# Optimization experiments

Hardware: AMD Instinct MI355X
Metric: run time of the kernel (lower is better)

The kernel has to match this reference:

```python
import math
import jax
import jax.numpy as jnp
from jax import lax

D_MODEL = 2048
BATCH = 2
SEQ = 4096
DEPTH = 4

GRID_W = 64
CTX_LEN = 256
N_MIXERS = 3
N_LAYERS_A = (DEPTH + 2) // N_MIXERS
N_LAYERS_B = (DEPTH + 1) // N_MIXERS
N_LAYERS_C = DEPTH // N_MIXERS
N_MOD = 9
D_FF = 5632
RMS_EPS = 1e-6
NEG_INF = -1e30
CHUNK = 128
A_WIDTH = D_MODEL
A_GROUPS = 16
A_GROUP_DIM = A_WIDTH // A_GROUPS
N_HEADS = 16
HEAD_DIM = D_MODEL // N_HEADS
WIN_H = 8
WIN_W = 16
C_WIDTH = D_MODEL
C_GROUP = 16
C_GROUPS = C_WIDTH // C_GROUP
C_STATE = 64
DT_MIN = 1e-3
DT_MAX = 1e-1


def _rms_norm(x, gain):
    xf = x.astype(jnp.float32)
    xf = xf * lax.rsqrt(jnp.mean(xf * xf, axis=-1, keepdims=True) + RMS_EPS)
    return (xf * gain.astype(jnp.float32)).astype(x.dtype)


def _adaln(cond, w, b):
    m = jax.nn.silu(cond) @ w + b
    return m.reshape(cond.shape[0], N_MOD, D_MODEL)


def _sublayer_in(h, gain, mod, s):
    shift = mod[:, 3 * s, None, :]
    scale = mod[:, 3 * s + 1, None, :]
    return _rms_norm(h, gain) * (1.0 + scale) + shift


def _sublayer_gate(mod, s):
    return mod[:, 3 * s + 2, None, :]


def _swiglu(x, w_gu, w_down):
    g, u = jnp.split(x @ w_gu, 2, axis=-1)
    return (jax.nn.silu(g) * u) @ w_down


def _chunk_gmlp(x, w_in, v_gain, w_s, b_s, w_out):
    bsz, length, _ = x.shape
    u, v = jnp.split(jax.nn.gelu(x @ w_in), 2, axis=-1)
    v = _rms_norm(v, v_gain).reshape(bsz, length // CHUNK, CHUNK, A_GROUPS, A_GROUP_DIM)
    s = jnp.einsum("gpq,bnqgc->bnpgc", w_s, v) + b_s.T[None, None, :, :, None]
    return (u * s.reshape(bsz, length, A_WIDTH)) @ w_out


def _nat_project(h, w_qkv, q_gain, k_gain):
    bsz, length, _ = h.shape
    qkv = (h @ w_qkv).reshape(bsz, length, 3, N_HEADS, HEAD_DIM)
    return _rms_norm(qkv[:, :, 0], q_gain), _rms_norm(qkv[:, :, 1], k_gain), qkv[:, :, 2]


def _neighbourhood_attention(h, hc, w_qkv, q_gain, k_gain, rpb, w_out, ctx_out):
    bsz, length, _ = h.shape
    rows = length // GRID_W
    kh = min(WIN_H, rows)
    scale = HEAD_DIM ** -0.5
    q, k, v = _nat_project(h, w_qkv, q_gain, k_gain)
    qc, kc, vc = _nat_project(hc, w_qkv, q_gain, k_gain)
    grid = (bsz, rows, GRID_W, N_HEADS, HEAD_DIM)
    q, k, v = q.reshape(grid), k.reshape(grid), v.reshape(grid)
    qcol = jnp.arange(GRID_W)[:, None]
    kcol = jnp.arange(GRID_W)[None, :]
    cstart = jnp.clip(qcol - WIN_W // 2, 0, GRID_W - WIN_W)
    col_valid = (kcol >= cstart) & (kcol < cstart + WIN_W)
    dc_idx = jnp.clip(kcol - qcol, 1 - WIN_W, WIN_W - 1) + (WIN_W - 1)
    n_win = kh * GRID_W

    def row_block(r):
        rstart = jnp.clip(r - kh // 2, 0, rows - kh)
        q_r = lax.dynamic_index_in_dim(q, r, axis=1, keepdims=False)
        k_r = lax.dynamic_slice_in_dim(k, rstart, kh, axis=1)
        v_r = lax.dynamic_slice_in_dim(v, rstart, kh, axis=1)
        dr_idx = rstart + jnp.arange(kh) - r + (WIN_H - 1)
        bias = rpb[:, dr_idx[None, :, None], dc_idx[:, None, :]]
        s_win = jnp.einsum("bqhd,bjkhd->bhqjk", q_r, k_r, preferred_element_type=jnp.float32) * scale
        s_win = jnp.where(col_valid[:, None, :], s_win + bias, NEG_INF)
        s_ctx = jnp.einsum("bqhd,bchd->bhqc", q_r, kc, preferred_element_type=jnp.float32) * scale
        p = jax.nn.softmax(jnp.concatenate([s_win.reshape(bsz, N_HEADS, GRID_W, n_win), s_ctx], axis=-1), axis=-1)
        p_win = p[..., :n_win].reshape(bsz, N_HEADS, GRID_W, kh, GRID_W).astype(v.dtype)
        p_ctx = p[..., n_win:].astype(vc.dtype)
        return jnp.einsum("bhqjk,bjkhd->bqhd", p_win, v_r) + jnp.einsum("bhqc,bchd->bqhd", p_ctx, vc)

    o = lax.map(row_block, jnp.arange(rows))
    y = jnp.moveaxis(o, 0, 1).reshape(bsz, length, D_MODEL) @ w_out
    y_ctx = None
    if ctx_out:
        s = jnp.einsum("bqhd,bkhd->bhqk", qc, kc, preferred_element_type=jnp.float32) * scale
        p = jax.nn.softmax(s, axis=-1).astype(vc.dtype)
        y_ctx = jnp.einsum("bhqk,bkhd->bqhd", p, vc).reshape(bsz, hc.shape[1], D_MODEL) @ w_out
    return y, y_ctx


def _ssm_combine(e1, e2):
    a1, b1 = e1
    a2, b2 = e2
    return a1 * a2, a2 * b1 + b2


def _s5_direction(u, uc, a_re, a_im, log_dt, b_re, b_im, c_re, c_im, reverse, ctx_out):
    f32 = jnp.float32
    lam = lax.complex(a_re.astype(f32), a_im.astype(f32))
    dt = jnp.exp(log_dt.astype(f32))[:, None]
    a_bar = jnp.exp(lam * dt)
    b_bar = ((a_bar - 1.0) / lam)[..., None] * lax.complex(b_re.astype(f32), b_im.astype(f32))
    b_bar_re, b_bar_im = jnp.real(b_bar), jnp.imag(b_bar)
    c_re32, c_im32 = c_re.astype(f32), c_im.astype(f32)

    def drive(w):
        wg = w.astype(f32).reshape(w.shape[0], w.shape[1], C_GROUPS, C_GROUP)
        return lax.complex(jnp.einsum("gpc,blgc->blgp", b_bar_re, wg),
                           jnp.einsum("gpc,blgc->blgp", b_bar_im, wg))

    def scan(bu):
        a = jnp.broadcast_to(a_bar, (1,) + bu.shape[1:])
        return lax.associative_scan(_ssm_combine, (a, bu), reverse=reverse, axis=1)[1]

    def readout(hs):
        y = (jnp.einsum("gcp,blgp->blgc", c_re32, jnp.real(hs))
             - jnp.einsum("gcp,blgp->blgc", c_im32, jnp.imag(hs)))
        return y.reshape(hs.shape[0], hs.shape[1], C_WIDTH)

    hs_ctx = scan(drive(uc))
    h0 = hs_ctx[:, 0] if reverse else hs_ctx[:, -1]
    start = -1 if reverse else 0
    bu = drive(u).at[:, start].add(a_bar * h0)
    y = readout(scan(bu))
    y_ctx = readout(hs_ctx) if ctx_out else None
    return y, y_ctx


def _glu(y, w_glu):
    a, g = jnp.split(jax.nn.gelu(y) @ w_glu, 2, axis=-1)
    return a * jax.nn.sigmoid(g)


def _s5_mixer(h, hc, w_in, a_re, a_im, log_dt, b_re, b_im, c_re, c_im, d_skip, w_glu, ctx_out):
    u = h @ w_in
    uc = hc @ w_in
    y = d_skip * u.astype(jnp.float32)
    y_ctx = d_skip * uc.astype(jnp.float32) if ctx_out else None
    for di, rev in enumerate((False, True)):
        yd, yd_ctx = _s5_direction(u, uc, a_re[di], a_im[di], log_dt[di], b_re[di], b_im[di],
                                   c_re[di], c_im[di], rev, ctx_out)
        y = y + yd
        if ctx_out:
            y_ctx = y_ctx + yd_ctx
    out_ctx = _glu(y_ctx, w_glu) if ctx_out else None
    return _glu(y, w_glu), out_ctx


def setup_inputs(seed: int = 0) -> dict:
    key = jax.random.key(seed)
    ks = iter(jax.random.split(key, 40))
    f32 = jnp.float32

    def nrm(shape, s):
        return jax.random.normal(next(ks), shape, f32) * s

    D = D_MODEL
    n_idx = jnp.arange(C_STATE, dtype=f32)
    return {
        "x": nrm((BATCH, SEQ, D), 1.0),
        "c": nrm((BATCH, D), 1.0),
        "ctx": nrm((BATCH, CTX_LEN, D), 1.0),
        "c_ctx": nrm((D,), 1.0),
        "w_ada": nrm((DEPTH, D, N_MOD * D), 0.5 * D ** -0.5),
        "b_ada": nrm((DEPTH, N_MOD * D), 0.02),
        "norm_g": 1.0 + nrm((DEPTH, 3, D), 0.02),
        "ffn_w_gu": nrm((DEPTH, 2, D, 2 * D_FF), D ** -0.5),
        "ffn_w_down": nrm((DEPTH, 2, D_FF, D), D_FF ** -0.5),
        "a_w_in": nrm((N_LAYERS_A, D, 2 * A_WIDTH), D ** -0.5),
        "a_v_gain": 1.0 + nrm((N_LAYERS_A, A_WIDTH), 0.02),
        "a_w_s": nrm((N_LAYERS_A, A_GROUPS, CHUNK, CHUNK), CHUNK ** -0.5),
        "a_b_s": nrm((N_LAYERS_A, A_GROUPS, CHUNK), 0.02),
        "a_w_out": nrm((N_LAYERS_A, A_WIDTH, D), A_WIDTH ** -0.5),
        "b_w_qkv": nrm((N_LAYERS_B, D, 3 * D), D ** -0.5),
        "b_q_gain": 1.0 + nrm((N_LAYERS_B, HEAD_DIM), 0.02),
        "b_k_gain": 1.0 + nrm((N_LAYERS_B, HEAD_DIM), 0.02),
        "b_rpb": nrm((N_LAYERS_B, N_HEADS, 2 * WIN_H - 1, 2 * WIN_W - 1), 0.02),
        "b_w_out": nrm((N_LAYERS_B, D, D), D ** -0.5),
        "c_w_in": nrm((N_LAYERS_C, D, C_WIDTH), D ** -0.5),
        "c_a_re": -0.5 + nrm((N_LAYERS_C, 2, C_GROUPS, C_STATE), 0.01),
        "c_a_im": math.pi * n_idx + nrm((N_LAYERS_C, 2, C_GROUPS, C_STATE), 0.01),
        "c_log_dt": jax.random.uniform(next(ks), (N_LAYERS_C, 2, C_GROUPS), f32,
                                       minval=math.log(DT_MIN), maxval=math.log(DT_MAX)),
        "c_b_re": nrm((N_LAYERS_C, 2, C_GROUPS, C_STATE, C_GROUP), (2 * C_GROUP) ** -0.5),
        "c_b_im": nrm((N_LAYERS_C, 2, C_GROUPS, C_STATE, C_GROUP), (2 * C_GROUP) ** -0.5),
        "c_c_re": nrm((N_LAYERS_C, 2, C_GROUPS, C_GROUP, C_STATE), (2 * C_STATE) ** -0.5),
        "c_c_im": nrm((N_LAYERS_C, 2, C_GROUPS, C_GROUP, C_STATE), (2 * C_STATE) ** -0.5),
        "c_d": nrm((N_LAYERS_C, C_WIDTH), 1.0),
        "c_w_glu": nrm((N_LAYERS_C, C_WIDTH, 2 * D), C_WIDTH ** -0.5),
    }


def reference(x, c, ctx, c_ctx, w_ada, b_ada, norm_g, ffn_w_gu, ffn_w_down,
              a_w_in, a_v_gain, a_w_s, a_b_s, a_w_out,
              b_w_qkv, b_q_gain, b_k_gain, b_rpb, b_w_out,
              c_w_in, c_a_re, c_a_im, c_log_dt, c_b_re, c_b_im, c_c_re, c_c_im, c_d, c_w_glu):
    h, hc = x, ctx
    for i in range(DEPTH):
        kind = i % N_MIXERS
        j = i // N_MIXERS
        last = i == DEPTH - 1
        ctx_in = (not last) or kind != 0
        ctx_out = not last
        mod = _adaln(c, w_ada[i], b_ada[i])
        mod_c = _adaln(c_ctx[None], w_ada[i], b_ada[i])

        h = h + 0.5 * _sublayer_gate(mod, 0) * _swiglu(_sublayer_in(h, norm_g[i, 0], mod, 0),
                                                       ffn_w_gu[i, 0], ffn_w_down[i, 0])
        if ctx_in:
            hc = hc + 0.5 * _sublayer_gate(mod_c, 0) * _swiglu(_sublayer_in(hc, norm_g[i, 0], mod_c, 0),
                                                               ffn_w_gu[i, 0], ffn_w_down[i, 0])
        xin = _sublayer_in(h, norm_g[i, 1], mod, 1)
        if kind == 0:
            y = _chunk_gmlp(xin, a_w_in[j], a_v_gain[j], a_w_s[j], a_b_s[j], a_w_out[j])
            y_c = None
            if ctx_out:
                xin_c = _sublayer_in(hc, norm_g[i, 1], mod_c, 1)
                y_c = _chunk_gmlp(xin_c, a_w_in[j], a_v_gain[j], a_w_s[j], a_b_s[j], a_w_out[j])
        elif kind == 1:
            xin_c = _sublayer_in(hc, norm_g[i, 1], mod_c, 1)
            y, y_c = _neighbourhood_attention(xin, xin_c, b_w_qkv[j], b_q_gain[j], b_k_gain[j],
                                              b_rpb[j], b_w_out[j], ctx_out)
        else:
            xin_c = _sublayer_in(hc, norm_g[i, 1], mod_c, 1)
            y, y_c = _s5_mixer(xin, xin_c, c_w_in[j], c_a_re[j], c_a_im[j], c_log_dt[j],
                               c_b_re[j], c_b_im[j], c_c_re[j], c_c_im[j], c_d[j], c_w_glu[j], ctx_out)
        h = h + _sublayer_gate(mod, 1) * y
        h = h + 0.5 * _sublayer_gate(mod, 2) * _swiglu(_sublayer_in(h, norm_g[i, 2], mod, 2),
                                                       ffn_w_gu[i, 1], ffn_w_down[i, 1])
        if ctx_out:
            hc = hc + _sublayer_gate(mod_c, 1) * y_c
            hc = hc + 0.5 * _sublayer_gate(mod_c, 2) * _swiglu(_sublayer_in(hc, norm_g[i, 2], mod_c, 2),
                                                               ffn_w_gu[i, 1], ffn_w_down[i, 1])
    return h
```

## Files before the change

### kernel.hip

```cpp
#include <hip/hip_runtime.h>
#include <cstdio>
#include <cstdint>
namespace pg8 {
#define PG8_LAS __attribute__((address_space(3)))
typedef unsigned short bf16_t;
typedef short bf16x8 __attribute__((ext_vector_type(8)));
typedef float f32x4 __attribute__((ext_vector_type(4)));
typedef unsigned u32x4 __attribute__((ext_vector_type(4)));
constexpr int BM = 256, BK = 64, HALF = 128, HTB = HALF * BK * 2  , STAGE_BYTES = 8 * HTB, NXCD = 8, WGM = 8;

__host__ __device__ __forceinline__ int lds_byte(int r, int c) { const int st = (r >> 4) * 2 + (c >> 5), rr = r & 15, cc = c & 31, ob = rr * 64 + cc * 2; return st * 1024 + (ob ^ (((ob >> 9) & 1) << 5)); }
__host__ __device__ __forceinline__ void stage_rc(int b, int& R, int& C) { const int st = b / 1024, sb = b % 1024, swz = sb ^ (((sb >> 9) & 1) << 5); R = (st >> 1) * 16 + swz / 64; C = (st & 1) * 32 + (swz % 64) / 2; }
__host__ __device__ __forceinline__ int perm32(int rho) { const int n = rho >> 4, i = rho & 15; return 8 * (i >> 2) + 4 * n + (i & 3); }

struct Unit { int pm, pn, kt0, nkt, part; };
struct Gemm { const bf16_t* A; const bf16_t* Bt; int M, N, K; };

struct StaticOrder {
    int nM, nN, nwg, G, c, nkt;
    __host__ __device__ void init(int M, int N, int K, int G_, int c_) { nM = M / BM; nN = N / BM; nwg = nM * nN; G = G_; c = c_; nkt = K / BK; }
    __host__ __device__ bool next(int i, Unit& u) const {
        const long L = (long)i * G + c; if (L >= nwg) return false;
        int wgid = (int)L; { const int q = nwg / NXCD, r = nwg % NXCD, xcd = wgid % NXCD, off = wgid / NXCD; wgid = (xcd < r ? xcd * (q + 1) : r * (q + 1) + (xcd - r) * q) + off; }
        const int nig = WGM * nN, gid = wgid / nig, fm = gid * WGM, gsz = (nM - fm) < WGM ? (nM - fm) : WGM;
// ... 267 lines not shown
}

__device__ __forceinline__ void xcd_barrier(const XcdBarrier& b) {
    asm volatile("s_waitcnt vmcnt(0)" ::: "memory");
    __syncthreads();
    if (threadIdx.x == 0) {
        unsigned* bar = b.bar;
        __builtin_amdgcn_s_waitcnt(0);
        unsigned nloc = b.st[0], nx = b.st[1];
        if (nloc == 0u) { xcd_barrier_complete(bar, b.x, nloc, nx); b.st[0] = nloc; b.st[1] = nx; }
        const unsigned old = xb_add(&bar[XB_XSUB(b.x)], 1u);
        const unsigned gen = old / nloc;
        if (old + 1u == (gen + 1u) * nloc) {
            __builtin_amdgcn_fence(__ATOMIC_RELEASE, "agent");
            asm volatile("s_waitcnt vmcnt(0)" ::: "memory");
            const unsigned og = xb_add(&bar[XB_TOP], 1u);
            const unsigned tg = og / nx;
            if (og + 1u == (tg + 1u) * nx) xb_add(&bar[XB_TOPGEN], 1u);
            else XB_SPIN(xb_ld(&bar[XB_TOPGEN]) == tg, bar);
            __builtin_amdgcn_fence(__ATOMIC_ACQUIRE, "agent");
            xb_add(&bar[XB_XGEN(b.x)], 1u);
            asm volatile("s_waitcnt vmcnt(0)" ::: "memory");
        } else {
            XB_SPIN(xb_ld(&bar[XB_XGEN(b.x)]) == gen, bar);
            __builtin_amdgcn_fence(__ATOMIC_ACQUIRE, "agent");
            asm volatile("s_waitcnt vmcnt(0)" ::: "memory");
        }
    }
    __syncthreads();
}
#define GAS __attribute__((address_space(1)))
typedef unsigned short bf16;
typedef float v4f __attribute__((ext_vector_type(4)));
typedef float v2f __attribute__((ext_vector_type(2)));
typedef float v16f __attribute__((ext_vector_type(16)));
typedef short b8 __attribute__((ext_vector_type(8)));
typedef unsigned v4u __attribute__((ext_vector_type(4)));
typedef unsigned v2u __attribute__((ext_vector_type(2)));
#define LDS_WAIT() asm volatile("s_waitcnt lgkmcnt(0)" ::: "memory")
#define MFMA32(a, b, c) __builtin_amdgcn_mfma_f32_32x32x16_bf16((a), (b), (c), 0, 0, 0)
#define MFMA16(a, b, c) __builtin_amdgcn_mfma_f32_16x16x32_bf16((a), (b), (c), 0, 0, 0)

using pg8::MODW;
constexpr int NWAVES = 8, NTHR = 512;
constexpr int D = 2048, DFF = 5632, ML = 8192, MC = 512, MT = 8704;
constexpr float RMS_EPS = 1e-6f;
#ifndef MK_ONE_LAUNCH
#define MK_ONE_LAUNCH 1
#endif
constexpr int NPHASES = 42;
#ifndef KSPLIT
#define KSPLIT 16
#endif
#ifndef NO_ATTN
#define NO_ATTN 0
#endif
#ifndef NO_SCAN
#define NO_SCAN 0
#endif
#ifndef NO_SPAT
#define NO_SPAT 0
#endif
#ifndef NO_P0
#define NO_P0 0
#endif

constexpr size_t MiB = 1u << 20;
constexpr size_t WS_CTL = 0;
constexpr size_t WS_VSS = 1 * MiB;
constexpr size_t WS_QKSS = 1 * MiB + 128 * 1024;
constexpr size_t WS_MOD = 3 * MiB;
constexpr size_t ZERO_BYTES = 4 * MiB;
constexpr size_t WS_HC = 4 * MiB;
constexpr size_t WS_XN = 8 * MiB;
constexpr size_t WS_ACT = 42 * MiB;
constexpr size_t WS_Y = 144 * MiB;
constexpr size_t WS_SLAB = 913 * MiB;
constexpr size_t WS_WGU = 280 * MiB, WS_WDN = 632 * MiB, WS_AWIN = 808 * MiB, WS_AWOUT = 840 * MiB, WS_AWS = 856 * MiB;
constexpr size_t WS_BQKV = 857 * MiB, WS_BWO = 881 * MiB, WS_CWIN = 889 * MiB, WS_CGLU = 897 * MiB, WS_END = 977 * MiB;
constexpr int CW_BAR = 4096, BAR_STRIDE = 3584;
static_assert((CW_BAR + 48 * BAR_STRIDE) * 4 <= (int)MiB, "ctl");
constexpr int LDS_BYTES = 147456;
constexpr int MISC_OFF = 131072 + 320;

__device__ __forceinline__ float bf2f(unsigned short b) { return __uint_as_float(((unsigned)b) << 16); }
__device__ __forceinline__ unsigned pk_bf16(float lo, float hi) { return pg8::cvt_pk_bf16(lo, hi); }
__device__ __forceinline__ unsigned pk_bf16_m(float lo, float hi) { unsigned r; asm volatile("v_cvt_pk_bf16_f32 %0, %1, %2\n\ts_nop 1" : "=v"(r) : "v"(lo), "v"(hi)); return r; }
__device__ __forceinline__ float wave_sum(float v) {
#pragma unroll
    for (int o = 1; o < 64; o <<= 1) v += __shfl_xor(v, o);
    return v;
}

#define OPAQUE_V(x) asm volatile("" : "+v"(x))
struct Args { const float* in[29]; float* out; unsigned char* ws; int ph_lo, ph_hi, li, pad; };

__device__ __forceinline__ void tr_item(const float* W, int K, int N, bf16* WT, int nh, int item, LAS float* scr, int lane) {
    const int nblk = N / 32, kb = item / nblk, nb = item - kb * nblk, k0 = 64 * kb, n0 = 32 * nb;
    int drow0 = n0; if (nh) { const int half = n0 >= nh ? 1 : 0, c = n0 - half * nh; drow0 = 256 * (c >> 7) + 128 * half + (c & 127); }
    const float* src = W + (size_t)k0 * N + n0 + (lane & 31) + (size_t)(lane >> 5) * N;
#pragma unroll 8
    for (int i = 0; i < 32; ++i) scr[(2 * i + (lane >> 5)) * 33 + (lane & 31)] = src[(size_t)(2 * i) * N];
    LDS_WAIT(); asm volatile("" ::: "memory");
    const int c = lane & 7;
#pragma unroll
    for (int j = 0; j < 4; ++j) { const int n = (lane >> 3) + 8 * j; const LAS float* s = scr + (8 * c) * 33 + n;
        v4u o; o.x = pk_bf16(s[0 * 33], s[1 * 33]); o.y = pk_bf16(s[2 * 33], s[3 * 33]); o.z = pk_bf16(s[4 * 33], s[5 * 33]); o.w = pk_bf16(s[6 * 33], s[7 * 33]);
        *(v4u*)(WT + (size_t)(drow0 + n) * K + k0 + 8 * c) = o; }
    LDS_WAIT(); asm volatile("" ::: "memory");
}
__device__ __forceinline__ void p0_prologue(const Args& a, LAS unsigned char* lds, int gw, int NGW, int tid, int lane, int wave) {
    OPAQUE_V(tid); OPAQUE_V(lane);
    LAS float* sl = (LAS float*)(lds + 73728);
    for (int i = tid; i < 3 * 2048; i += NTHR) { const float v = i < 4096 ? a.in[1][i] : a.in[3][i - 4096]; sl[i] = v / (1.0f + __expf(-v)); }
    __syncthreads();
    LAS float* scr = (LAS float*)(lds + wave * 8704);
    unsigned char* ws = a.ws;
    constexpr int I_ADA = 4 * 72 * 16, I_GU = 32 * 352, I_DN = 88 * 64, I_AIN = 32 * 128, I_SQ = 32 * 64, I_QKV = 32 * 192, I_WS = 256, I_HC = 256;
    constexpr int NITEMS = I_ADA + 8 * I_GU + 8 * I_DN + 2 * I_AIN + 2 * I_SQ + I_QKV + I_SQ + I_SQ + I_AIN + I_WS + I_HC;
    for (int it = gw; it < NITEMS; it += NGW) {
        int r = it;
        if (r < I_ADA) {
            const int layer = r / 1152, rr = r - layer * 1152, cb = rr >> 4, ks = rr & 15, n0 = cb * 256 + lane * 4, k0 = ks * 128;
            const float* Wp = a.in[4] + (size_t)layer * 2048 * MODW + (size_t)k0 * MODW + n0;
            v4f a0 = {0.f, 0.f, 0.f, 0.f}, a1 = a0, a2 = a0;
#pragma unroll 8
            for (int k = 0; k < 128; ++k) { const v4f w = *(const v4f*)(Wp + (size_t)k * MODW); a0 += w * sl[k0 + k]; a1 += w * sl[2048 + k0 + k]; a2 += w * sl[4096 + k0 + k]; }
            if (ks == 0) { const v4f bv = *(const v4f*)(a.in[5] + (size_t)layer * MODW + n0); a0 += bv; a1 += bv; a2 += bv; }
            float* mp = (float*)(ws + WS_MOD) + (size_t)layer * 3 * MODW + n0;
#pragma unroll
            for (int j = 0; j < 4; ++j) { unsafeAtomicAdd(mp + j, a0[j]); unsafeAtomicAdd(mp + MODW + j, a1[j]); unsafeAtomicAdd(mp + 2 * MODW + j, a2[j]); }
            continue; }
        r -= I_ADA;
        if (r < 8 * I_GU) { const int f = r / I_GU; tr_item(a.in[7] + (size_t)f * 2048 * 11264, 2048, 11264, (bf16*)(ws + WS_WGU) + (size_t)f * 11264 * 2048, 5632, r - f * I_GU, scr, lane); continue; } r -= 8 * I_GU;
        if (r < 8 * I_DN) { const int f = r / I_DN; tr_item(a.in[8] + (size_t)f * 5632 * 2048, 5632, 2048, (bf16*)(ws + WS_WDN) + (size_t)f * 2048 * 5632, 0, r - f * I_DN, scr, lane); continue; } r -= 8 * I_DN;
        if (r < 2 * I_AIN) { const int j = r / I_AIN; tr_item(a.in[9] + (size_t)j * 2048 * 4096, 2048, 4096, (bf16*)(ws + WS_AWIN) + (size_t)j * 4096 * 2048, 0, r - j * I_AIN, scr, lane); continue; } r -= 2 * I_AIN;
        if (r < 2 * I_SQ) { const int j = r / I_SQ; tr_item(a.in[13] + (size_t)j * 2048 * 2048, 2048, 2048, (bf16*)(ws + WS_AWOUT) + (size_t)j * 2048 * 2048, 0, r - j * I_SQ, scr, lane); continue; } r -= 2 * I_SQ;
        if (r < I_QKV) { tr_item(a.in[14], 2048, 6144, (bf16*)(ws + WS_BQKV), 0, r, scr, lane); continue; } r -= I_QKV;
        if (r < I_SQ) { tr_item(a.in[18], 2048, 2048, (bf16*)(ws + WS_BWO), 0, r, scr, lane); continue; } r -= I_SQ;
        if (r < I_SQ) { tr_item(a.in[19], 2048, 2048, (bf16*)(ws + WS_CWIN), 0, r, scr, lane); continue; } r -= I_SQ;
        if (r < I_AIN) { tr_item(a.in[28], 2048, 4096, (bf16*)(ws + WS_CGLU), 2048, r, scr, lane); continue; } r -= I_AIN;
        if (r >= I_WS) { r -= I_WS; const v4f* s = (const v4f*)(a.in[2] + (size_t)r * 4096) + lane; v4f* d = (v4f*)((float*)(ws + WS_HC) + (size_t)r * 4096) + lane;
#pragma unroll
          for (int j = 0; j < 16; ++j) d[64 * j] = s[64 * j];
          continue; }
        { const float* s = a.in[11] + (size_t)r * 2048 + lane * 4; bf16* d = (bf16*)(ws + WS_AWS) + (size_t)r * 2048 + lane * 4;
#pragma unroll
          for (int j = 0; j < 8; ++j) { const v4f v = *(const v4f*)(s + 256 * j); v2u o; o.x = pk_bf16(v[0], v[1]); o.y = pk_bf16(v[2], v[3]); *(v2u*)(d + 256 * j) = o; } }
    }
}

__device__ __forceinline__ void norm_phase(const float* hlat, float* hctx, const float* slab, const float* gain, const float* modl, int s, bf16* xn, int M, int gw, int NGW, int lane) {
    OPAQUE_V(lane);
    for (int row = gw; row < M; row += NGW) {
        const bool isctx = row >= ML; const int cls = isctx ? 2 : (row >> 12);
        const v4f* xr = (const v4f*)(isctx ? hctx + (size_t)(row - ML) * D : hlat + (size_t)row * D) + lane;
        const v4f* sh = (const v4f*)(modl + cls * MODW + (3 * s) * D) + lane; const v4f* sc = sh + D / 4; const v4f* gn = (const v4f*)gain + lane;
        v4f v[8]; float ss = 0.f;
#pragma unroll
        for (int j = 0; j < 8; ++j) v[j] = xr[64 * j];
        if (isctx && slab) {
            for (int sl = 0; sl < KSPLIT; ++sl) { const v4f* pr = (const v4f*)(slab + ((size_t)sl * 512 + (row - ML)) * D) + lane;
#pragma unroll
                for (int j = 0; j < 8; ++j) v[j] += pr[64 * j]; }
            v4f* xw = (v4f*)(hctx + (size_t)(row - ML) * D) + lane;
#pragma unroll
            for (int j = 0; j < 8; ++j) xw[64 * j] = v[j];
        }
#pragma unroll
        for (int j = 0; j < 8; ++j) ss += (v[j][0] * v[j][0] + v[j][1] * v[j][1]) + (v[j][2] * v[j][2] + v[j][3] * v[j][3]);
        const float r = rsqrtf(wave_sum(ss) * (1.0f / D) + RMS_EPS);
        v2u* o = (v2u*)(xn + (size_t)row * D) + lane;
#pragma unroll
        for (int j = 0; j < 8; ++j) { const v4f y = v[j] * r * gn[64 * j] * (sc[64 * j] + 1.0f) + sh[64 * j]; v2u w; w.x = pk_bf16(y[0], y[1]); w.y = pk_bf16(y[2], y[3]); o[64 * j] = w; }
    }
}

__device__ __forceinline__ void spatial_phase(const bf16* uv, const float* vss, const bf16* wsb, const float* vgain, const float* bsg, bf16* su, int nchunk,
                                              LAS unsigned char* lds, int vcu, int G, int tid, int lane, int wave) {
    OPAQUE_V(tid); OPAQUE_V(lane);
    LAS float* rq = (LAS float*)lds;
    const int h = lane >> 5, r32 = lane & 31, cb = wave & 3, pb0 = (wave >> 2) * 2;
    for (int unit = vcu; unit < nchunk * 16; unit += G) {
        const int ch = unit >> 4, g = unit & 15, row0 = ch * 128;
        __syncthreads();
        if (tid < 128) rq[tid] = rsqrtf(vss[row0 + tid] * (1.0f / D) + RMS_EPS);
        __syncthreads();
        const bf16* vp = uv + (size_t)row0 * 4096 + 2048 + 128 * g + 32 * cb + r32;
        b8 Af[8];
#pragma unroll
        for (int s = 0; s < 8; ++s) { float x[8];
#pragma unroll
            for (int j = 0; j < 8; ++j) { const int q = 16 * s + 8 * h + j; x[j] = bf2f(vp[(size_t)q * 4096]) * rq[q]; }
            v4u w; w.x = pk_bf16_m(x[0], x[1]); w.y = pk_bf16_m(x[2], x[3]); w.z = pk_bf16_m(x[4], x[5]); w.w = pk_bf16_m(x[6], x[7]); Af[s] = __builtin_bit_cast(b8, w); }
        v16f acc[2];
#pragma unroll
        for (int pbi = 0; pbi < 2; ++pbi) {
#pragma unroll
            for (int i = 0; i < 16; ++i) acc[pbi][i] = 0.f;
            const bf16* wp = wsb + ((size_t)g * 128 + 32 * (pb0 + pbi) + r32) * 128 + 8 * h;
#pragma unroll
            for (int s = 0; s < 8; ++s) { const b8 Bf = *(const b8*)(wp + 16 * s); acc[pbi] = MFMA32(Af[s], Bf, acc[pbi]); } }
#pragma unroll
        for (int pbi = 0; pbi < 2; ++pbi) { const int p = 32 * (pb0 + pbi) + r32; const float bsp = bsg[g * 128 + p]; const size_t row = (size_t)(row0 + p);
#pragma unroll
            for (int i4 = 0; i4 < 4; ++i4) { const int cc = 128 * g + 32 * cb + 8 * i4 + 4 * h; const v4f vg = *(const v4f*)(vgain + cc);
                const v2u uu = *(const v2u*)(uv + row * 4096 + cc);
                const float u0 = __uint_as_float(uu.x << 16), u1 = __uint_as_float(uu.x & 0xffff0000u), u2 = __uint_as_float(uu.y << 16), u3 = __uint_as_float(uu.y & 0xffff0000u);
                v2u w; w.x = pk_bf16(u0 * (acc[pbi][4 * i4 + 0] * vg[0] + bsp), u1 * (acc[pbi][4 * i4 + 1] * vg[1] + bsp)); w.y = pk_bf16(u2 * (acc[pbi][4 * i4 + 2] * vg[2] + bsp), u3 * (acc[pbi][4 * i4 + 3] * vg[3] + bsp));
                *(v2u*)(su + row * D + cc) = w; } }
    }
}

__device__ __forceinline__ void attn_phase(const bf16* qkv, const float* qkss, const float* qgain, const float* kgain, const float* rpb, bf16* o, int gw, int NGW, int lane) {
    OPAQUE_V(lane);
    const int h = lane >> 5, r32 = lane & 31;
    constexpr int NU_LAT = 2 * 16 * 64 * 2, NU_CTX = 2 * 16 * 8;
    for (int wu = gw; wu < NU_LAT + NU_CTX; wu += NGW) {
        const bool lat = wu < NU_LAT;
        int b, hd, qrow, r = 0, qh = 0, rstart = 0;
        if (lat) { qh = wu & 1; r = (wu >> 1) & 63; hd = (wu >> 7) & 15; b = wu >> 11; qrow = b * 4096 + r * 64 + 32 * qh + r32; rstart = r - 4 < 0 ? 0 : (r - 4 > 56 ? 56 : r - 4); }
        else { const int w = wu - NU_LAT; hd = (w >> 3) & 15; b = w >> 7; qrow = ML + b * 256 + 32 * (w & 7) + r32; }
        const float rqv = rsqrtf(qkss[(size_t)hd * MT + qrow] * (1.0f / 128.0f) + RMS_EPS) * 0.08838834764831845f;
        const bf16* qp = qkv + (size_t)qrow * 6144 + 128 * hd + 8 * h;
        b8 Qf[8];
#pragma unroll
        for (int s = 0; s < 8; ++s) { const v4u raw = *(const v4u*)(qp + 16 * s); const int d0 = 16 * s + 8 * h;
            const v4f g0 = *(const v4f*)(qgain + d0), g1 = *(const v4f*)(qgain + d0 + 4), k0 = *(const v4f*)(kgain + d0), k1 = *(const v4f*)(kgain + d0 + 4);
            v4u w;
            w.x = pk_bf16_m(__uint_as_float(raw.x << 16) * rqv * g0[0] * k0[0], __uint_as_float(raw.x & 0xffff0000u) * rqv * g0[1] * k0[1]);
            w.y = pk_bf16_m(__uint_as_float(raw.y << 16) * rqv * g0[2] * k0[2], __uint_as_float(raw.y & 0xffff0000u) * rqv * g0[3] * k0[3]);
            w.z = pk_bf16_m(__uint_as_float(raw.z << 16) * rqv * g1[0] * k1[0], __uint_as_float(raw.z & 0xffff0000u) * rqv * g1[1] * k1[1]);
            w.w = pk_bf16_m(__uint_as_float(raw.w << 16) * rqv * g1[2] * k1[2], __uint_as_float(raw.w & 0xffff0000u) * rqv * g1[3] * k1[3]);
            Qf[s] = __builtin_bit_cast(b8, w); }
        v16f Oacc[4];
#pragma unroll
        for (int db = 0; db < 4; ++db)
#pragma unroll
            for (int i = 0; i < 16; ++i) Oacc[db][i] = 0.f;
        float lsum = 0.f;
        const int ntile = lat ? 24 : 8, qc = 32 * qh + r32, cstart = qc - 8 < 0 ? 0 : (qc - 8 > 48 ? 48 : qc - 8);
        for (int kt = 0; kt < ntile; ++kt) {
            const bool win = lat && kt < 16;
            const int krow0 = win ? b * 4096 + 64 * rstart + 32 * kt : ML + b * 256 + 32 * (lat ? kt - 16 : kt);
            const bf16* kp = qkv + (size_t)(krow0 + r32) * 6144 + 2048 + 128 * hd + 8 * h;
            v16f sacc;
#pragma unroll
            for (int i = 0; i < 16; ++i) sacc[i] = 0.f;
#pragma unroll
            for (int s = 0; s < 8; ++s) { const b8 Kf = *(const b8*)(kp + 16 * s); sacc = MFMA32(Kf, Qf[s], sacc); }
            const float* rkp = qkss + (size_t)(16 + hd) * MT + krow0 + 4 * h;
            const float* bp = rpb + (size_t)(hd * 15 + (rstart + (kt >> 1) - r + 7)) * 31 + 15 - qc + 32 * (kt & 1);
            float p[16];
#pragma unroll
            for (int i4 = 0; i4 < 4; ++i4) { const v4f rk = *(const v4f*)(rkp + 8 * i4);
#pragma unroll
                for (int j = 0; j < 4; ++j) { const int key = 8 * i4 + 4 * h + j; const float sc = sacc[4 * i4 + j] * rsqrtf(rk[j] * (1.0f / 128.0f) + RMS_EPS);
                    float pv;
                    if (win) { const int kc = 32 * (kt & 1) + key; const bool valid = (unsigned)(kc - cstart) < 16u; const float bias = valid ? bp[key] : 0.f; pv = valid ? __expf(sc + bias) : 0.f; }
                    else pv = __expf(sc);
                    p[4 * i4 + j] = pv; lsum += pv; } }
            const bf16* vp = qkv + (size_t)krow0 * 6144 + 4096 + 128 * hd + r32;
// ... 52 lines not shown
            else { rb = bi_ < 8 ? ML + b * 256 + 255 - 32 * bi_ : b * 4096 + 4095 - 32 * (bi_ - 8); sg = -1; }
            const b8 Uf = *(const b8*)(ub + (size_t)(rb + sg * r32) * D + 16 * g + 8 * h);
#pragma unroll
            for (int cb = 0; cb < 4; ++cb) { v16f z;
#pragma unroll
                for (int i = 0; i < 16; ++i) z[i] = 0.f;
                const v16f dacc = MFMA32(Uf, Bf[cb], z);
#pragma unroll
                for (int i = 0; i < 16; ++i) BU[((i & 3) + 8 * (i >> 2) + 4 * h) * 128 + 32 * cb + r32] = dacc[i]; }
            LDS_WAIT(); asm volatile("" ::: "memory");
            v2f bu[32];
#pragma unroll
            for (int i = 0; i < 32; ++i) bu[i] = *(const LAS v2f*)(BU + i * 128 + 2 * p);
#pragma unroll
            for (int i = 0; i < 32; ++i) { const float nr = ar * hr - ai * hi + bu[i][0], ni = ar * hi + ai * hr + bu[i][1]; hr = nr; hi = ni;
                *(LAS unsigned*)(HS + i * 272 + 4 * p) = pk_bf16(hr, hi); }
            LDS_WAIT(); asm volatile("" ::: "memory");
#pragma unroll
            for (int tb = 0; tb < 2; ++tb) { v4f ya = {0.f, 0.f, 0.f, 0.f};
#pragma unroll
                for (int ks = 0; ks < 4; ++ks) { const b8 Hf = *(const LAS b8*)(HS + (16 * tb + ch) * 272 + (32 * ks + 8 * l4) * 2); ya = MFMA16(Cf[ks], Hf, ya); }
                const int row = rb + sg * (16 * tb + ch);
                *(v4f*)(ybuf + ((size_t)dir * MT + row) * D + 16 * g + 4 * l4) = ya; }
        }
    }
}
__device__ __forceinline__ void s5post_phase(const bf16* ub, const float* ybuf, const float* cd, bf16* xg, int M, int gw, int NGW, int lane) {
    OPAQUE_V(lane);
    for (int row = gw; row < M; row += NGW) {
        const v2u* up = (const v2u*)(ub + (size_t)row * D) + lane; const v4f* yf = (const v4f*)(ybuf + (size_t)row * D) + lane; const v4f* yr = (const v4f*)(ybuf + ((size_t)MT + row) * D) + lane;
        const v4f* dp = (const v4f*)cd + lane; v2u* o = (v2u*)(xg + (size_t)row * D) + lane;
#pragma unroll
        for (int j = 0; j < 8; ++j) { const v2u uu = up[64 * j]; const v4f d = dp[64 * j], a = yf[64 * j], c = yr[64 * j];
            const float y0 = d[0] * __uint_as_float(uu.x << 16) + a[0] + c[0], y1 = d[1] * __uint_as_float(uu.x & 0xffff0000u) + a[1] + c[1];
            const float y2 = d[2] * __uint_as_float(uu.y << 16) + a[2] + c[2], y3 = d[3] * __uint_as_float(uu.y & 0xffff0000u) + a[3] + c[3];
            v2u w; w.x = pk_bf16(pg8::fgelu(y0), pg8::fgelu(y1)); w.y = pk_bf16(pg8::fgelu(y2), pg8::fgelu(y3)); o[64 * j] = w; }
    }
}

__global__ void __launch_bounds__(NTHR, 2) fwd_kernel(Args a) {
    extern __shared__ __attribute__((aligned(16))) unsigned char lds_raw[];
    LAS unsigned char* lds = (LAS unsigned char*)lds_raw;
    volatile LAS unsigned* MISC = (volatile LAS unsigned*)(lds + MISC_OFF);
    const int tid = threadIdx.x, lane = tid & 63, wave = __builtin_amdgcn_readfirstlane(tid >> 6);
    const int G = gridDim.x, bx = blockIdx.x, vcu = (G % 8 == 0) ? (bx % 8) * (G / 8) + bx / 8 : bx;
    const int gw = vcu * NWAVES + wave, NGW = G * NWAVES;
    for (int u = tid; u < (LDS_BYTES - 131072) / 4; u += NTHR) ((LAS unsigned*)(lds + 131072))[u] = 0u;
    __syncthreads();
    unsigned char* ws = a.ws;
    XcdBarrier bar = xcd_barrier_post((unsigned*)(ws + WS_CTL) + CW_BAR + a.li * BAR_STRIDE, MISC + 8);
    const int lo = a.ph_lo, hi = a.ph_hi;
    int pc = 0;
#define PH_IN (lo <= pc && pc < hi)
#define PH_END() do { if (pc + 1 < hi) xcd_barrier(bar); } while (0)
    float* mod = (float*)(ws + WS_MOD); float* hc = (float*)(ws + WS_HC);
    bf16* xn = (bf16*)(ws + WS_XN); bf16* act = (bf16*)(ws + WS_ACT); float* ybuf = (float*)(ws + WS_Y);
    float* vss = (float*)(ws + WS_VSS); float* qkss = (float*)(ws + WS_QKSS); float* slab = (float*)(ws + WS_SLAB);
    bool pend = false;

    if (PH_IN) { if (!NO_P0) p0_prologue(a, lds, gw, NGW, tid, lane, wave); PH_END(); } ++pc;

    for (int f = 0; f < 8; ++f) {
        const int layer = f >> 1, sub = f & 1, kind = layer % 3, M = (layer == 3) ? ML : MT;
        const float* modl = mod + (size_t)layer * 3 * MODW;
        const float* hin_l = (f == 0) ? a.in[0] : (const float*)a.out;
        if (PH_IN) { norm_phase(hin_l, hc, pend ? slab : nullptr, a.in[6] + (size_t)(layer * 3 + 2 * sub) * D, modl, 2 * sub, xn, M, gw, NGW, lane); PH_END(); } ++pc; pend = false;
        if (PH_IN) { pg8::Gemm g{xn, (const bf16*)(ws + WS_WGU) + (size_t)f * 11264 * 2048, M, 11264, 2048}; pg8::StaticOrder S; S.init(M, 11264, 2048, G, bx);
            pg8::EpiSwiglu E{act, DFF}; pg8::gemm_phase<pg8::EpiSwiglu, pg8::StaticOrder, true, true>(lds, g, S, E); PH_END(); } ++pc;
        if (PH_IN) { pg8::Gemm g{act, (const bf16*)(ws + WS_WDN) + (size_t)f * 2048 * 5632, M, 2048, DFF}; pg8::SplitOrder S; S.init(2048, DFF, G, bx, KSPLIT, M > ML);
            pg8::EpiRes E{hin_l, hc, a.out, hc, modl + (6 * sub + 2) * D, slab, 0.5f}; pg8::gemm_phase<pg8::EpiRes, pg8::SplitOrder, true, true>(lds, g, S, E); PH_END(); } ++pc; pend = M > ML;
        if (sub == 0) {
            const int j = layer / 3;
            if (PH_IN) { norm_phase(a.out, hc, pend ? slab : nullptr, a.in[6] + (size_t)(layer * 3 + 1) * D, modl, 1, xn, M, gw, NGW, lane); PH_END(); } ++pc; pend = false;
            if (kind == 0) {
                if (PH_IN) { pg8::Gemm g{xn, (const bf16*)(ws + WS_AWIN) + (size_t)j * 4096 * 2048, M, 4096, 2048}; pg8::StaticOrder S; S.init(M, 4096, 2048, G, bx);
                    pg8::EpiBf<1> E{act, 4096, vss + (size_t)j * MT}; pg8::gemm_phase<pg8::EpiBf<1>, pg8::StaticOrder, true, true>(lds, g, S, E); PH_END(); } ++pc;
                if (PH_IN) { if (!NO_SPAT) spatial_phase(act, vss + (size_t)j * MT, (const bf16*)(ws + WS_AWS) + (size_t)j * 16 * 128 * 128, a.in[10] + (size_t)j * D, a.in[12] + (size_t)j * 16 * 128, xn, M / 128, lds, vcu, G, tid, lane, wave); PH_END(); } ++pc;
            } else if (kind == 1) {
                if (PH_IN) { pg8::Gemm g{xn, (const bf16*)(ws + WS_BQKV), M, 6144, 2048}; pg8::StaticOrder S; S.init(M, 6144, 2048, G, bx);
                    pg8::EpiBf<2> E{act, 6144, qkss}; pg8::gemm_phase<pg8::EpiBf<2>, pg8::StaticOrder, true, true>(lds, g, S, E); PH_END(); } ++pc;
                if (PH_IN) { if (!NO_ATTN) attn_phase(act, qkss, a.in[15], a.in[16], a.in[17], xn, gw, NGW, lane); PH_END(); } ++pc;
            } else {
                if (PH_IN) { pg8::Gemm g{xn, (const bf16*)(ws + WS_CWIN), M, 2048, 2048}; pg8::StaticOrder S; S.init(M, 2048, 2048, G, bx);
                    pg8::EpiBf<0> E{act, 2048, nullptr}; pg8::gemm_phase<pg8::EpiBf<0>, pg8::StaticOrder, true, true>(lds, g, S, E); PH_END(); } ++pc;
                if (PH_IN) { if (!NO_SCAN) scan_phase(act, a.in[20], a.in[21], a.in[22], a.in[23], a.in[24], a.in[25], a.in[26], ybuf, lds, bx, G, wave, lane); PH_END(); } ++pc;
                if (PH_IN) { s5post_phase(act, ybuf, a.in[27], xn, M, gw, NGW, lane); PH_END(); } ++pc;
            }
            if (kind != 2) {
                if (PH_IN) { const bf16* wo = kind == 0 ? (const bf16*)(ws + WS_AWOUT) + (size_t)j * 2048 * 2048 : (const bf16*)(ws + WS_BWO);
                    pg8::Gemm g{xn, wo, M, 2048, 2048}; pg8::SplitOrder S; S.init(2048, 2048, G, bx, KSPLIT, M > ML);
                    pg8::EpiRes E{a.out, hc, a.out, hc, modl + 5 * D, slab, 1.0f}; pg8::gemm_phase<pg8::EpiRes, pg8::SplitOrder, true, true>(lds, g, S, E); PH_END(); } ++pc; pend = M > ML;
            } else {
                if (PH_IN) { pg8::Gemm g{xn, (const bf16*)(ws + WS_CGLU), M, 4096, 2048}; pg8::StaticOrder S; S.init(M, 4096, 2048, G, bx);
                    pg8::EpiGluRes E{a.out, hc, a.out, hc, modl + 5 * D}; pg8::gemm_phase<pg8::EpiGluRes, pg8::StaticOrder, true, true>(lds, g, S, E); PH_END(); } ++pc;
            }
        }
    }
#undef PH_IN
#undef PH_END
}

extern "C" void kernel_launch(void* const* d_in, const int* in_sizes, int n_in, void* d_out, int out_size, void* d_ws, size_t ws_size, hipStream_t stream) {
    static int grid = 0;
    if (grid == 0) {
        if (n_in != 29 || out_size != ML * D || ws_size < WS_END) { fprintf(stderr, "kernel_launch: unexpected shapes (n_in %d out %d ws %zu)\n", n_in, out_size, ws_size); grid = -1; return; }
        int dev = 0, cus = 0, per_cu = 0;
        if (hipGetDevice(&dev) != hipSuccess || hipDeviceGetAttribute(&cus, hipDeviceAttributeMultiprocessorCount, dev) != hipSuccess) { grid = -1; return; }
        if (hipFuncSetAttribute((const void*)fwd_kernel, hipFuncAttributeMaxDynamicSharedMemorySize, LDS_BYTES) != hipSuccess) { fprintf(stderr, "kernel_launch: hipFuncSetAttribute failed\n"); grid = -1; return; }
        if (hipOccupancyMaxActiveBlocksPerMultiprocessor(&per_cu, (const void*)fwd_kernel, NTHR, LDS_BYTES) != hipSuccess || per_cu < 1) fprintf(stderr, "kernel_launch: occupancy query says %d blocks per CU\n", per_cu);
        (void)hipGetLastError();
        grid = cus;
    }
    if (grid < 0) return;
    if (hipMemsetAsync(d_ws, 0, ZERO_BYTES, stream) != hipSuccess) { fprintf(stderr, "kernel_launch: memset failed\n"); return; }
    Args a{};
    for (int i = 0; i < 29; ++i) a.in[i] = (const float*)d_in[i];
    a.out = (float*)d_out; a.ws = (unsigned char*)d_ws; a.pad = 0;
#if MK_ONE_LAUNCH
    a.ph_lo = 0; a.ph_hi = NPHASES; a.li = 0;
    hipLaunchKernelGGL(fwd_kernel, dim3(grid), dim3(NTHR), LDS_BYTES, stream, a);
#else
    for (int k = 0; k < NPHASES; ++k) { a.ph_lo = k; a.ph_hi = k + 1; a.li = k;
        hipLaunchKernelGGL(fwd_kernel, dim3(grid), dim3(NTHR), LDS_BYTES, stream, a); }
#endif
    const hipError_t le = hipPeekAtLastError();
    if (le != hipSuccess) fprintf(stderr, "kernel_launch: launch failed: %s\n", hipGetErrorName(le));
}
```

Measured before the change: 6.844 ms.

## Rework norm and spatial-gating phases to wave-granular work split, add probe macros

The RMSNorm phase now handles latent rows per wave and moves the context rows, including the split-K slab reduction, into a block-level routine with an LDS cross-wave reduction. The spatial gMLP phase changes from block units with a 4x2 wave split to per-wave items that each compute all four 32-row output blocks for one 32-channel slice. Raw loads are hoisted ahead of the conversion so they can be in flight together. Default-off probe macros for repeating phases and barriers are also added, and the NO_* skip switches are removed from several phases.

```diff
diff --git a/kernel.hip b/kernel.hip
--- a/kernel.hip
+++ b/kernel.hip
@@ -343,6 +343,30 @@
 #ifndef KSPLIT
 #define KSPLIT 16
 #endif
+#ifndef PROBE_GU
+#define PROBE_GU 0
+#endif
+#ifndef PROBE_DOWN
+#define PROBE_DOWN 0
+#endif
+#ifndef PROBE_P0
+#define PROBE_P0 0
+#endif
+#ifndef PROBE_ATTN
+#define PROBE_ATTN 0
+#endif
+#ifndef PROBE_SCAN
+#define PROBE_SCAN 0
+#endif
+#ifndef PROBE_SPAT
+#define PROBE_SPAT 0
+#endif
+#ifndef PROBE_NORM
+#define PROBE_NORM 0
+#endif
+#ifndef PROBE_BAR
+#define PROBE_BAR 0
+#endif
 #ifndef NO_ATTN
 #define NO_ATTN 0
 #endif
@@ -400,7 +424,7 @@
         *(v4u*)(WT + (size_t)(drow0 + n) * K + k0 + 8 * c) = o; }
     LDS_WAIT(); asm volatile("" ::: "memory");
 }
-__device__ __forceinline__ void p0_prologue(const Args& a, LAS unsigned char* lds, int gw, int NGW, int tid, int lane, int wave) {
+__device__ __forceinline__ void p0_prologue(const Args& a, LAS unsigned char* lds, int gw, int NGW, int tid, int lane, int wave, int it0) {
     OPAQUE_V(tid); OPAQUE_V(lane);
     LAS float* sl = (LAS float*)(lds + 73728);
     for (int i = tid; i < 3 * 2048; i += NTHR) { const float v = i < 4096 ? a.in[1][i] : a.in[3][i - 4096]; sl[i] = v / (1.0f + __expf(-v)); }
@@ -409,7 +433,7 @@
     unsigned char* ws = a.ws;
     constexpr int I_ADA = 4 * 72 * 16, I_GU = 32 * 352, I_DN = 88 * 64, I_AIN = 32 * 128, I_SQ = 32 * 64, I_QKV = 32 * 192, I_WS = 256, I_HC = 256;
     constexpr int NITEMS = I_ADA + 8 * I_GU + 8 * I_DN + 2 * I_AIN + 2 * I_SQ + I_QKV + I_SQ + I_SQ + I_AIN + I_WS + I_HC;
-    for (int it = gw; it < NITEMS; it += NGW) {
+    for (int it = gw + it0; it < NITEMS; it += NGW) {
         int r = it;
         if (r < I_ADA) {
             const int layer = r / 1152, rr = r - layer * 1152, cb = rr >> 4, ks = rr & 15, n0 = cb * 256 + lane * 4, k0 = ks * 128;
@@ -441,64 +465,82 @@
     }
 }
 
-__device__ __forceinline__ void norm_phase(const float* hlat, float* hctx, const float* slab, const float* gain, const float* modl, int s, bf16* xn, int M, int gw, int NGW, int lane) {
-    OPAQUE_V(lane);
-    for (int row = gw; row < M; row += NGW) {
-        const bool isctx = row >= ML; const int cls = isctx ? 2 : (row >> 12);
-        const v4f* xr = (const v4f*)(isctx ? hctx + (size_t)(row - ML) * D : hlat + (size_t)row * D) + lane;
+__device__ __forceinline__ void ctx_rows(float* hctx, const float* slab, const float* gain, const float* modl, int s, bf16* xn, LAS unsigned char* lds, int blk, int G, int tid, int lane, int wave) {
+    LAS float* red = (LAS float*)(lds + 131072 + 1024);
+    const v4f* sh = (const v4f*)(modl + 2 * MODW + (3 * s) * D) + tid; const v4f* sc = sh + D / 4; const v4f gn = ((const v4f*)gain)[tid];
+    for (int cr = blk; cr < MC; cr += G) {
+        v4f* xr = (v4f*)(hctx + (size_t)cr * D) + tid;
+        v4f v = *xr;
+        if (slab) { v4f pv[KSPLIT];
+#pragma unroll
+            for (int sl = 0; sl < KSPLIT; ++sl) pv[sl] = ((const v4f*)(slab + ((size_t)sl * MC + cr) * D))[tid];
+#pragma unroll
+            for (int sl = 0; sl < KSPLIT; ++sl) v += pv[sl];
+            *xr = v; }
+        const float ss = wave_sum((v[0] * v[0] + v[1] * v[1]) + (v[2] * v[2] + v[3] * v[3]));
+        __syncthreads();
+        if (lane == 0) red[wave] = ss;
+        __syncthreads();
+        float tot = 0.f;
+#pragma unroll
+        for (int w = 0; w < NWAVES; ++w) tot += red[w];
+        const float r = rsqrtf(tot * (1.0f / D) + RMS_EPS);
+        const v4f y = v * r * gn * (*sc + 1.0f) + *sh; v2u w2; w2.x = pk_bf16(y[0], y[1]); w2.y = pk_bf16(y[2], y[3]);
+        ((v2u*)(xn + (size_t)(ML + cr) * D))[tid] = w2;
+    }
+}
+__device__ __forceinline__ void norm_phase(const float* hlat, float* hctx, const float* slab, const float* gain, const float* modl, int s, bf16* xn, int M, LAS unsigned char* lds, int blk, int G, int gw, int NGW, int tid, int lane, int wave) {
+    OPAQUE_V(lane); OPAQUE_V(tid);
+    for (int row = gw; row < ML; row += NGW) {
+        const int cls = row >> 12;
+        const v4f* xr = (const v4f*)(hlat + (size_t)row * D) + lane;
         const v4f* sh = (const v4f*)(modl + cls * MODW + (3 * s) * D) + lane; const v4f* sc = sh + D / 4; const v4f* gn = (const v4f*)gain + lane;
         v4f v[8]; float ss = 0.f;
 #pragma unroll
-        for (int j = 0; j < 8; ++j) v[j] = xr[64 * j];
-        if (isctx && slab) {
-            for (int sl = 0; sl < KSPLIT; ++sl) { const v4f* pr = (const v4f*)(slab + ((size_t)sl * 512 + (row - ML)) * D) + lane;
-#pragma unroll
-                for (int j = 0; j < 8; ++j) v[j] += pr[64 * j]; }
-            v4f* xw = (v4f*)(hctx + (size_t)(row - ML) * D) + lane;
-#pragma unroll
-            for (int j = 0; j < 8; ++j) xw[64 * j] = v[j];
-        }
-#pragma unroll
-        for (int j = 0; j < 8; ++j) ss += (v[j][0] * v[j][0] + v[j][1] * v[j][1]) + (v[j][2] * v[j][2] + v[j][3] * v[j][3]);
+        for (int j = 0; j < 8; ++j) { v[j] = xr[64 * j]; ss += (v[j][0] * v[j][0] + v[j][1] * v[j][1]) + (v[j][2] * v[j][2] + v[j][3] * v[j][3]); }
         const float r = rsqrtf(wave_sum(ss) * (1.0f / D) + RMS_EPS);
         v2u* o = (v2u*)(xn + (size_t)row * D) + lane;
 #pragma unroll
         for (int j = 0; j < 8; ++j) { const v4f y = v[j] * r * gn[64 * j] * (sc[64 * j] + 1.0f) + sh[64 * j]; v2u w; w.x = pk_bf16(y[0], y[1]); w.y = pk_bf16(y[2], y[3]); o[64 * j] = w; }
     }
+    if (M > ML) ctx_rows(hctx, slab, gain, modl, s, xn, lds, blk, G, tid, lane, wave);
 }
 
 __device__ __forceinline__ void spatial_phase(const bf16* uv, const float* vss, const bf16* wsb, const float* vgain, const float* bsg, bf16* su, int nchunk,
-                                              LAS unsigned char* lds, int vcu, int G, int tid, int lane, int wave) {
-    OPAQUE_V(tid); OPAQUE_V(lane);
-    LAS float* rq = (LAS float*)lds;
-    const int h = lane >> 5, r32 = lane & 31, cb = wave & 3, pb0 = (wave >> 2) * 2;
-    for (int unit = vcu; unit < nchunk * 16; unit += G) {
-        const int ch = unit >> 4, g = unit & 15, row0 = ch * 128;
-        __syncthreads();
-        if (tid < 128) rq[tid] = rsqrtf(vss[row0 + tid] * (1.0f / D) + RMS_EPS);
-        __syncthreads();
-        const bf16* vp = uv + (size_t)row0 * 4096 + 2048 + 128 * g + 32 * cb + r32;
+                                              LAS unsigned char* lds, int gw, int NGW, int lane, int wave) {
+    OPAQUE_V(lane);
+    LAS float* rq = (LAS float*)(lds + wave * 512);
+    const int h = lane >> 5, r32 = lane & 31;
+    for (int item = gw; item < nchunk * 64; item += NGW) {
+        const int cb = item & 3, g = (item >> 2) & 15, ch = item >> 6, row0 = ch * 128;
+        rq[lane] = rsqrtf(vss[row0 + lane] * (1.0f / D) + RMS_EPS); rq[64 + lane] = rsqrtf(vss[row0 + 64 + lane] * (1.0f / D) + RMS_EPS);
+        const bf16* vp = uv + (size_t)row0 * 4096 + 2048 + 128 * g + 32 * cb + r32 + (size_t)(8 * h) * 4096;
+        unsigned short raw[64];
+#pragma unroll
+        for (int s = 0; s < 8; ++s)
+#pragma unroll
+            for (int j = 0; j < 8; ++j) raw[8 * s + j] = vp[(size_t)(16 * s + j) * 4096];
+        LDS_WAIT(); asm volatile("" ::: "memory");
         b8 Af[8];
 #pragma unroll
-        for (int s = 0; s < 8; ++s) { float x[8];
-#pragma unroll
-            for (int j = 0; j < 8; ++j) { const int q = 16 * s + 8 * h + j; x[j] = bf2f(vp[(size_t)q * 4096]) * rq[q]; }
-            v4u w; w.x = pk_bf16_m(x[0], x[1]); w.y = pk_bf16_m(x[2], x[3]); w.z = pk_bf16_m(x[4], x[5]); w.w = pk_bf16_m(x[6], x[7]); Af[s] = __builtin_bit_cast(b8, w); }
-        v16f acc[2];
-#pragma unroll
-        for (int pbi = 0; pbi < 2; ++pbi) {
-#pragma unroll
-            for (int i = 0; i < 16; ++i) acc[pbi][i] = 0.f;
-            const bf16* wp = wsb + ((size_t)g * 128 + 32 * (pb0 + pbi) + r32) * 128 + 8 * h;
-#pragma unroll
-            for (int s = 0; s < 8; ++s) { const b8 Bf = *(const b8*)(wp + 16 * s); acc[pbi] = MFMA32(Af[s], Bf, acc[pbi]); } }
-#pragma unroll
-        for (int pbi = 0; pbi < 2; ++pbi) { const int p = 32 * (pb0 + pbi) + r32; const float bsp = bsg[g * 128 + p]; const size_t row = (size_t)(row0 + p);
+        for (int s = 0; s < 8; ++s) { const v4f q0 = *(const LAS v4f*)(rq + 16 * s + 8 * h), q1 = *(const LAS v4f*)(rq + 16 * s + 8 * h + 4);
+            v4u w; w.x = pk_bf16_m(bf2f(raw[8 * s + 0]) * q0[0], bf2f(raw[8 * s + 1]) * q0[1]); w.y = pk_bf16_m(bf2f(raw[8 * s + 2]) * q0[2], bf2f(raw[8 * s + 3]) * q0[3]);
+            w.z = pk_bf16_m(bf2f(raw[8 * s + 4]) * q1[0], bf2f(raw[8 * s + 5]) * q1[1]); w.w = pk_bf16_m(bf2f(raw[8 * s + 6]) * q1[2], bf2f(raw[8 * s + 7]) * q1[3]); Af[s] = __builtin_bit_cast(b8, w); }
+        v16f acc[4];
+#pragma unroll
+        for (int pb = 0; pb < 4; ++pb) {
+#pragma unroll
+            for (int i = 0; i < 16; ++i) acc[pb][i] = 0.f;
+            const bf16* wp = wsb + ((size_t)g * 128 + 32 * pb + r32) * 128 + 8 * h;
+#pragma unroll
+            for (int s = 0; s < 8; ++s) { const b8 Bf = *(const b8*)(wp + 16 * s); acc[pb] = MFMA32(Af[s], Bf, acc[pb]); } }
+#pragma unroll
+        for (int pb = 0; pb < 4; ++pb) { const int p = 32 * pb + r32; const float bsp = bsg[g * 128 + p]; const size_t row = (size_t)(row0 + p);
 #pragma unroll
             for (int i4 = 0; i4 < 4; ++i4) { const int cc = 128 * g + 32 * cb + 8 * i4 + 4 * h; const v4f vg = *(const v4f*)(vgain + cc);
                 const v2u uu = *(const v2u*)(uv + row * 4096 + cc);
                 const float u0 = __uint_as_float(uu.x << 16), u1 = __uint_as_float(uu.x & 0xffff0000u), u2 = __uint_as_float(uu.y << 16), u3 = __uint_as_float(uu.y & 0xffff0000u);
-                v2u w; w.x = pk_bf16(u0 * (acc[pbi][4 * i4 + 0] * vg[0] + bsp), u1 * (acc[pbi][4 * i4 + 1] * vg[1] + bsp)); w.y = pk_bf16(u2 * (acc[pbi][4 * i4 + 2] * vg[2] + bsp), u3 * (acc[pbi][4 * i4 + 3] * vg[3] + bsp));
+                v2u w; w.x = pk_bf16(u0 * (acc[pb][4 * i4 + 0] * vg[0] + bsp), u1 * (acc[pb][4 * i4 + 1] * vg[1] + bsp)); w.y = pk_bf16(u2 * (acc[pb][4 * i4 + 2] * vg[2] + bsp), u3 * (acc[pb][4 * i4 + 3] * vg[3] + bsp));
                 *(v2u*)(su + row * D + cc) = w; } }
     }
 }
@@ -657,38 +699,41 @@
     const int lo = a.ph_lo, hi = a.ph_hi;
     int pc = 0;
 #define PH_IN (lo <= pc && pc < hi)
-#define PH_END() do { if (pc + 1 < hi) xcd_barrier(bar); } while (0)
+#define PH_END() do { if (pc + 1 < hi) { xcd_barrier(bar); for (int pb_ = 0; pb_ < PROBE_BAR; ++pb_) xcd_barrier(bar); } } while (0)
     float* mod = (float*)(ws + WS_MOD); float* hc = (float*)(ws + WS_HC);
     bf16* xn = (bf16*)(ws + WS_XN); bf16* act = (bf16*)(ws + WS_ACT); float* ybuf = (float*)(ws + WS_Y);
     float* vss = (float*)(ws + WS_VSS); float* qkss = (float*)(ws + WS_QKSS); float* slab = (float*)(ws + WS_SLAB);
     bool pend = false;
 
-    if (PH_IN) { if (!NO_P0) p0_prologue(a, lds, gw, NGW, tid, lane, wave); PH_END(); } ++pc;
+    if (PH_IN) { p0_prologue(a, lds, gw, NGW, tid, lane, wave, 0); for (int rp = 0; rp < PROBE_P0; ++rp) { xcd_barrier(bar); p0_prologue(a, lds, gw, NGW, tid, lane, wave, 3 * NGW); } PH_END(); } ++pc;
 
     for (int f = 0; f < 8; ++f) {
         const int layer = f >> 1, sub = f & 1, kind = layer % 3, M = (layer == 3) ? ML : MT;
         const float* modl = mod + (size_t)layer * 3 * MODW;
         const float* hin_l = (f == 0) ? a.in[0] : (const float*)a.out;
-        if (PH_IN) { norm_phase(hin_l, hc, pend ? slab : nullptr, a.in[6] + (size_t)(layer * 3 + 2 * sub) * D, modl, 2 * sub, xn, M, gw, NGW, lane); PH_END(); } ++pc; pend = false;
+        if (PH_IN) { norm_phase(hin_l, hc, pend ? slab : nullptr, a.in[6] + (size_t)(layer * 3 + 2 * sub) * D, modl, 2 * sub, xn, M, lds, bx, G, gw, NGW, tid, lane, wave);
+            for (int rp = 0; rp < PROBE_NORM; ++rp) { xcd_barrier(bar); norm_phase(hin_l, hc, nullptr, a.in[6] + (size_t)(layer * 3 + 2 * sub) * D, modl, 2 * sub, xn, M, lds, bx, G, gw, NGW, tid, lane, wave); } PH_END(); } ++pc; pend = false;
         if (PH_IN) { pg8::Gemm g{xn, (const bf16*)(ws + WS_WGU) + (size_t)f * 11264 * 2048, M, 11264, 2048}; pg8::StaticOrder S; S.init(M, 11264, 2048, G, bx);
-            pg8::EpiSwiglu E{act, DFF}; pg8::gemm_phase<pg8::EpiSwiglu, pg8::StaticOrder, true, true>(lds, g, S, E); PH_END(); } ++pc;
+            pg8::EpiSwiglu E{act, DFF}; for (int rp = 0; rp <= PROBE_GU; ++rp) { if (rp) xcd_barrier(bar); pg8::gemm_phase<pg8::EpiSwiglu, pg8::StaticOrder, true, true>(lds, g, S, E); } PH_END(); } ++pc;
         if (PH_IN) { pg8::Gemm g{act, (const bf16*)(ws + WS_WDN) + (size_t)f * 2048 * 5632, M, 2048, DFF}; pg8::SplitOrder S; S.init(2048, DFF, G, bx, KSPLIT, M > ML);
-            pg8::EpiRes E{hin_l, hc, a.out, hc, modl + (6 * sub + 2) * D, slab, 0.5f}; pg8::gemm_phase<pg8::EpiRes, pg8::SplitOrder, true, true>(lds, g, S, E); PH_END(); } ++pc; pend = M > ML;
+            pg8::EpiRes E{hin_l, hc, a.out, hc, modl + (6 * sub + 2) * D, slab, 0.5f};
+            for (int rp = 0; rp < PROBE_DOWN; ++rp) { pg8::EpiRes E2{hin_l, hc, ybuf, ybuf, modl + (6 * sub + 2) * D, ybuf + 17 * 1024 * 1024, 0.5f}; pg8::gemm_phase<pg8::EpiRes, pg8::SplitOrder, true, true>(lds, g, S, E2); xcd_barrier(bar); }
+            pg8::gemm_phase<pg8::EpiRes, pg8::SplitOrder, true, true>(lds, g, S, E); PH_END(); } ++pc; pend = M > ML;
         if (sub == 0) {
             const int j = layer / 3;
-            if (PH_IN) { norm_phase(a.out, hc, pend ? slab : nullptr, a.in[6] + (size_t)(layer * 3 + 1) * D, modl, 1, xn, M, gw, NGW, lane); PH_END(); } ++pc; pend = false;
+            if (PH_IN) { norm_phase(a.out, hc, pend ? slab : nullptr, a.in[6] + (size_t)(layer * 3 + 1) * D, modl, 1, xn, M, lds, bx, G, gw, NGW, tid, lane, wave); PH_END(); } ++pc; pend = false;
             if (kind == 0) {
                 if (PH_IN) { pg8::Gemm g{xn, (const bf16*)(ws + WS_AWIN) + (size_t)j * 4096 * 2048, M, 4096, 2048}; pg8::StaticOrder S; S.init(M, 4096, 2048, G, bx);
                     pg8::EpiBf<1> E{act, 4096, vss + (size_t)j * MT}; pg8::gemm_phase<pg8::EpiBf<1>, pg8::StaticOrder, true, true>(lds, g, S, E); PH_END(); } ++pc;
-                if (PH_IN) { if (!NO_SPAT) spatial_phase(act, vss + (size_t)j * MT, (const bf16*)(ws + WS_AWS) + (size_t)j * 16 * 128 * 128, a.in[10] + (size_t)j * D, a.in[12] + (size_t)j * 16 * 128, xn, M / 128, lds, vcu, G, tid, lane, wave); PH_END(); } ++pc;
+                if (PH_IN) { for (int rp = 0; rp <= PROBE_SPAT; ++rp) spatial_phase(act, vss + (size_t)j * MT, (const bf16*)(ws + WS_AWS) + (size_t)j * 16 * 128 * 128, a.in[10] + (size_t)j * D, a.in[12] + (size_t)j * 16 * 128, xn, M / 128, lds, gw, NGW, lane, wave); PH_END(); } ++pc;
             } else if (kind == 1) {
                 if (PH_IN) { pg8::Gemm g{xn, (const bf16*)(ws + WS_BQKV), M, 6144, 2048}; pg8::StaticOrder S; S.init(M, 6144, 2048, G, bx);
                     pg8::EpiBf<2> E{act, 6144, qkss}; pg8::gemm_phase<pg8::EpiBf<2>, pg8::StaticOrder, true, true>(lds, g, S, E); PH_END(); } ++pc;
-                if (PH_IN) { if (!NO_ATTN) attn_phase(act, qkss, a.in[15], a.in[16], a.in[17], xn, gw, NGW, lane); PH_END(); } ++pc;
+                if (PH_IN) { for (int rp = 0; rp <= PROBE_ATTN; ++rp) attn_phase(act, qkss, a.in[15], a.in[16], a.in[17], xn, gw, NGW, lane); PH_END(); } ++pc;
             } else {
                 if (PH_IN) { pg8::Gemm g{xn, (const bf16*)(ws + WS_CWIN), M, 2048, 2048}; pg8::StaticOrder S; S.init(M, 2048, 2048, G, bx);
                     pg8::EpiBf<0> E{act, 2048, nullptr}; pg8::gemm_phase<pg8::EpiBf<0>, pg8::StaticOrder, true, true>(lds, g, S, E); PH_END(); } ++pc;
-                if (PH_IN) { if (!NO_SCAN) scan_phase(act, a.in[20], a.in[21], a.in[22], a.in[23], a.in[24], a.in[25], a.in[26], ybuf, lds, bx, G, wave, lane); PH_END(); } ++pc;
+                if (PH_IN) { for (int rp = 0; rp <= PROBE_SCAN; ++rp) scan_phase(act, a.in[20], a.in[21], a.in[22], a.in[23], a.in[24], a.in[25], a.in[26], ybuf, lds, bx, G, wave, lane); PH_END(); } ++pc;
                 if (PH_IN) { s5post_phase(act, ybuf, a.in[27], xn, M, gw, NGW, lane); PH_END(); } ++pc;
             }
             if (kind != 2) {
```

Result: faster. 6.590 ms (-3.7%).
